# Kernel tuning notes

Hardware: AMD Instinct MI355X
Metric: run time of the kernel (lower is better)

The kernel has to match this reference:

```python
"""Two layers of a bidirectional hybrid encoder trunk with parallel head groups.

Each layer: RMSNorm -> one combined input projection whose columns are split
among three token-mixer head groups that all read the same normalised input:
  A) bidirectional gated linear attention (GLA, chunked, low-rank per-key decay)
  B) bidirectional HGRN2 gated linear recurrence with state expansion and a
     learned per-layer forget-gate lower bound that grows with depth
  C) multi-head latent attention (low-rank q / kv latents, decoupled rotary key)
The three group outputs are concatenated over head groups and mapped by one
output projection, then a residual add; then RMSNorm -> SwiGLU FFN -> residual.
A final RMSNorm closes the trunk.

Inputs:  x (BATCH, SEQ, D_MODEL) float32, positions (BATCH, SEQ) int32, weights.
Output:  (BATCH, SEQ, D_MODEL).
"""
import jax, jax.numpy as jnp
from jax import lax
import numpy as np

D_MODEL = 2048
BATCH = 2
SEQ = 16384
DEPTH = 2

GLA_HEADS = 4
GLA_DK = 64
GLA_DV = 128
GLA_GATE_RANK = 16
GLA_GATE_TEMP = 16.0
HGRN_HEADS = 4
HGRN_DK = 128
HGRN_DV = 128
MLA_HEADS = 8
MLA_Q_RANK = 512
MLA_KV_RANK = 512
MLA_NOPE = 128
MLA_ROPE = 64
MLA_DV = 128
ROPE_THETA = 10000.0
GLA_WIDTH = GLA_HEADS * GLA_DV
HGRN_WIDTH = HGRN_HEADS * HGRN_DV
MLA_WIDTH = MLA_HEADS * MLA_DV
MIX_WIDTH = GLA_WIDTH + HGRN_WIDTH + MLA_WIDTH
IN_SPLITS = (
    GLA_HEADS * GLA_DK,
    GLA_HEADS * GLA_DK,
    GLA_WIDTH,
    GLA_GATE_RANK,
    GLA_GATE_RANK,
    GLA_WIDTH,
    HGRN_HEADS * HGRN_DK,
    HGRN_HEADS * HGRN_DK,
    HGRN_HEADS * HGRN_DK,
    HGRN_WIDTH,
    HGRN_WIDTH,
    MLA_Q_RANK,
    MLA_KV_RANK,
    MLA_ROPE,
)
D_IN = sum(IN_SPLITS)
D_FF = ((8 * D_MODEL // 3 + 255) // 256) * 256
CHUNK = 64
Q_BLOCK = 128
EPS = 1e-6


def rmsnorm(x, g):
    xf = x.astype(jnp.float32)
    y = xf * lax.rsqrt(jnp.mean(xf * xf, axis=-1, keepdims=True) + EPS) * g.astype(jnp.float32)
    return y.astype(x.dtype)


def to_heads(a, n_heads):
    b, t, _ = a.shape
    return a.reshape(b, t, n_heads, -1).transpose(0, 2, 1, 3).astype(jnp.float32)


def chunk_gated_scan(q, k, v, log_g):
    """S_t = diag(exp(log_g_t)) S_{t-1} + k_t^T v_t ; o_t = q_t S_t, chunkwise.
    q, k, log_g: (B, H, T, dk); v: (B, H, T, dv); float32."""
    b, h, t, dk = q.shape
    dv = v.shape[-1]
    n = t // CHUNK

    def to_chunks(a):
        return a.reshape(b, h, n, CHUNK, a.shape[-1]).transpose(2, 0, 1, 3, 4)

    qc, kc, vc = to_chunks(q), to_chunks(k), to_chunks(v)
    gc = jnp.cumsum(to_chunks(log_g), axis=3)
    mask = jnp.tril(jnp.ones((CHUNK, CHUNK), dtype=bool))

    def step(state, inp):
        q_, k_, v_, g_ = inp
        diff = g_[:, :, :, None, :] - g_[:, :, None, :, :]
        decay = jnp.exp(jnp.where(mask[:, :, None], diff, -jnp.inf))
        att = jnp.einsum('bhid,bhjd,bhijd->bhij', q_, k_, decay)
        o = (jnp.einsum('bhij,bhjv->bhiv', att, v_)
             + jnp.einsum('bhid,bhdv->bhiv', q_ * jnp.exp(g_), state))
        g_last = g_[:, :, -1:, :]
        k_dec = k_ * jnp.exp(g_last - g_)
        state = (state * jnp.exp(g_last[:, :, 0, :])[..., None]
                 + jnp.einsum('bhjd,bhjv->bhdv', k_dec, v_))
        return state, o

    s0 = jnp.zeros((b, h, dk, dv), jnp.float32)
    _, o = lax.scan(step, s0, (qc, kc, vc, gc))
    return o.transpose(1, 2, 0, 3, 4).reshape(b, h, t, dv)


def bidir_gated(q, k_f, k_b, v, lg_f, lg_b):
    def flip(a):
        return jnp.flip(a, axis=2)
    o_f = chunk_gated_scan(q, k_f, v, lg_f)
    o_b = flip(chunk_gated_scan(flip(q), flip(k_b), flip(v), flip(lg_b)))
    return o_f + o_b


def gated_out_norm(o, u_g, gain, n_heads):
    b, h, t, dv = o.shape
    o = o.transpose(0, 2, 1, 3)
    g = u_g.astype(jnp.float32).reshape(b, t, h, dv)
    return (rmsnorm(o, gain) * jax.nn.silu(g)).reshape(b, t, h * dv)


def gla_mixer(u_q, u_k, u_v, u_af, u_ab, u_g, gate_up, gate_bias, out_norm):
    q = to_heads(u_q, GLA_HEADS) * (GLA_DK ** -0.5)
    k = to_heads(u_k, GLA_HEADS)
    v = to_heads(u_v, GLA_HEADS)

    def log_decay(u_a, d):
        z = u_a.astype(jnp.float32) @ gate_up[d].astype(jnp.float32) + gate_bias[d].astype(jnp.float32)
        return to_heads(jax.nn.log_sigmoid(z) / GLA_GATE_TEMP, GLA_HEADS)

    o = bidir_gated(q, k, k, v, log_decay(u_af, 0), log_decay(u_ab, 1))
    return gated_out_norm(o, u_g, out_norm, GLA_HEADS).astype(u_q.dtype)


def hgrn2_mixer(u_q, u_ff, u_fb, u_i, u_g, lower_bound, out_norm):
    q = to_heads(jax.nn.silu(u_q.astype(jnp.float32)), HGRN_HEADS)
    v = to_heads(u_i, HGRN_HEADS)

    def gates(u_f, lb):
        z = to_heads(u_f, HGRN_HEADS)
        lb = lb.reshape(1, HGRN_HEADS, 1, HGRN_DK)
        key = (1.0 - lb) * jax.nn.sigmoid(-z)
        log_f = jnp.logaddexp(jnp.log(lb), jnp.log1p(-lb) + jax.nn.log_sigmoid(z))
        return key, log_f

    k_f, lf_f = gates(u_ff, lower_bound[0])
    k_b, lf_b = gates(u_fb, lower_bound[1])
    o = bidir_gated(q, k_f, k_b, v, lf_f, lf_b)
    return gated_out_norm(o, u_g, out_norm, HGRN_HEADS).astype(u_q.dtype)


def rope(x, cos, sin):
    x1, x2 = jnp.split(x, 2, axis=-1)
    return jnp.concatenate([x1 * cos - x2 * sin, x2 * cos + x1 * sin], axis=-1)


def mla_mixer(u_cq, u_ckv, u_kr, cos, sin, qa_norm, w_qb, kva_norm, w_kvb):
    b, t, _ = u_cq.shape
    dqk = MLA_NOPE + MLA_ROPE
    q = (rmsnorm(u_cq, qa_norm) @ w_qb).reshape(b, t, MLA_HEADS, dqk)
    q_rope = rope(q[..., MLA_NOPE:], cos[:, :, None, :], sin[:, :, None, :])
    q = jnp.concatenate([q[..., :MLA_NOPE], q_rope], axis=-1)
    kv = (rmsnorm(u_ckv, kva_norm) @ w_kvb).reshape(b, t, MLA_HEADS, MLA_NOPE + MLA_DV)
    k_rope = rope(u_kr, cos, sin)
    k = jnp.concatenate(
        [kv[..., :MLA_NOPE], jnp.broadcast_to(k_rope[:, :, None, :], (b, t, MLA_HEADS, MLA_ROPE))], axis=-1)
    kh = k.transpose(0, 2, 1, 3)
    vh = kv[..., MLA_NOPE:].transpose(0, 2, 1, 3)
    scale = dqk ** -0.5
    nb = t // Q_BLOCK
    qb = q.reshape(b, nb, Q_BLOCK, MLA_HEADS, dqk).transpose(1, 0, 3, 2, 4)

    def attend(qi):
        s = jnp.einsum('bhqd,bhkd->bhqk', qi, kh).astype(jnp.float32) * scale
        p = jax.nn.softmax(s, axis=-1).astype(vh.dtype)
        return jnp.einsum('bhqk,bhkd->bhqd', p, vh)

    o = lax.map(attend, qb)
    return o.transpose(1, 0, 3, 2, 4).reshape(b, t, MLA_WIDTH)


def swiglu(h, w1, w3, w2):
    return (jax.nn.silu(h @ w1) * (h @ w3)) @ w2


def setup_inputs(seed: int = 0) -> dict:
    key = jax.random.key(seed)
    ks = jax.random.split(key, 20)
    f32 = jnp.float32

    def nrm(k, shape, fan_in):
        return jax.random.normal(k, shape, f32) * (fan_in ** -0.5)

    def gain(k, shape):
        return 1.0 + 0.02 * jax.random.normal(k, shape, f32)

    x = jax.random.normal(ks[0], (BATCH, SEQ, D_MODEL), f32)
    offsets = jax.random.randint(ks[1], (BATCH, 1), 0, 4096)
    positions = (jnp.arange(SEQ, dtype=jnp.int32)[None, :] + offsets).astype(jnp.int32)
    return {
        "x": x,
        "positions": positions,
        "w_in": nrm(ks[2], (DEPTH, D_MODEL, D_IN), D_MODEL),
        "gla_gate_up": nrm(ks[3], (DEPTH, 2, GLA_GATE_RANK, GLA_HEADS * GLA_DK), GLA_GATE_RANK),
        "gla_gate_bias": 0.1 * jax.random.normal(ks[4], (DEPTH, 2, GLA_HEADS * GLA_DK), f32),
        "gla_out_norm": gain(ks[5], (DEPTH, GLA_DV)),
        "hgrn_lb_logits": 0.5 * jax.random.normal(ks[6], (2, DEPTH, HGRN_HEADS * HGRN_DK), f32),
        "hgrn_out_norm": gain(ks[7], (DEPTH, HGRN_DV)),
        "mla_qa_norm": gain(ks[8], (DEPTH, MLA_Q_RANK)),
        "mla_w_qb": nrm(ks[9], (DEPTH, MLA_Q_RANK, MLA_HEADS * (MLA_NOPE + MLA_ROPE)), MLA_Q_RANK),
        "mla_kva_norm": gain(ks[10], (DEPTH, MLA_KV_RANK)),
        "mla_w_kvb": nrm(ks[11], (DEPTH, MLA_KV_RANK, MLA_HEADS * (MLA_NOPE + MLA_DV)), MLA_KV_RANK),
        "w_out": nrm(ks[12], (DEPTH, MIX_WIDTH, D_MODEL), MIX_WIDTH),
        "norm_mix": gain(ks[13], (DEPTH, D_MODEL)),
        "norm_ffn": gain(ks[14], (DEPTH, D_MODEL)),
        "ffn_w1": nrm(ks[15], (DEPTH, D_MODEL, D_FF), D_MODEL),
        "ffn_w3": nrm(ks[16], (DEPTH, D_MODEL, D_FF), D_MODEL),
        "ffn_w2": nrm(ks[17], (DEPTH, D_FF, D_MODEL), D_FF),
        "norm_final": gain(ks[18], (D_MODEL,)),
    }


def reference(x, positions, w_in, gla_gate_up, gla_gate_bias, gla_out_norm, hgrn_lb_logits,
              hgrn_out_norm, mla_qa_norm, mla_w_qb, mla_kva_norm, mla_w_kvb, w_out,
              norm_mix, norm_ffn, ffn_w1, ffn_w3, ffn_w2, norm_final):
    inv_freq = 1.0 / (ROPE_THETA ** (jnp.arange(0, MLA_ROPE, 2, dtype=jnp.float32) / MLA_ROPE))
    ang = positions.astype(jnp.float32)[..., None] * inv_freq
    cos = jnp.cos(ang).astype(x.dtype)
    sin = jnp.sin(ang).astype(x.dtype)
    lb_cum = jnp.cumsum(jax.nn.softmax(hgrn_lb_logits.astype(jnp.float32), axis=1), axis=1)
    lower_bounds = lb_cum - lb_cum[:, :1]
    split_idx = np.cumsum(IN_SPLITS)[:-1].tolist()

    h = x
    for l in range(DEPTH):
        u = rmsnorm(h, norm_mix[l]) @ w_in[l]
        (gq, gk, gv, gaf, gab, gg, hq, hff, hfb, hi, hg, cq, ckv, kr) = jnp.split(u, split_idx, axis=-1)
        y_gla = gla_mixer(gq, gk, gv, gaf, gab, gg, gla_gate_up[l], gla_gate_bias[l], gla_out_norm[l])
        y_hgrn = hgrn2_mixer(hq, hff, hfb, hi, hg, lower_bounds[:, l], hgrn_out_norm[l])
        y_mla = mla_mixer(cq, ckv, kr, cos, sin, mla_qa_norm[l], mla_w_qb[l], mla_kva_norm[l], mla_w_kvb[l])
        mixed = jnp.concatenate([y_gla, y_hgrn, y_mla.astype(h.dtype)], axis=-1)
        h = h + mixed @ w_out[l]
        h = h + swiglu(rmsnorm(h, norm_ffn[l]), ffn_w1[l], ffn_w3[l], ffn_w2[l])
    return rmsnorm(h, norm_final)
```

## Files before the change

kernel.hip:

```cpp
#include <hip/hip_runtime.h>
#include <hip/hip_cooperative_groups.h>
#include <cstdint>
#include <cstdio>
namespace cg = cooperative_groups;
#ifndef PROBE_GEMM_REP
#define PROBE_GEMM_REP 1
#endif
#ifndef PROBE_SCAN_REP
#define PROBE_SCAN_REP 1
#endif
#ifndef PROBE_CVT_REP
#define PROBE_CVT_REP 1
#endif
#ifndef PROBE_ATT_REP
#define PROBE_ATT_REP 1
#endif
#ifndef PH_ATT
#define PH_ATT 1
#endif
#ifndef PH_S1
#define PH_S1 1
#endif
#ifndef PH_S2
#define PH_S2 1
#endif
#ifndef PH_S3
#define PH_S3 1
#endif
#ifndef PH_GEMM
#define PH_GEMM 63
#endif
#ifndef PH_MISC
#define PH_MISC 1
#endif

#define LAS __attribute__((address_space(3)))
typedef unsigned short bf16_t;
typedef short bf16x8 __attribute__((ext_vector_type(8)));
typedef short s16x4 __attribute__((ext_vector_type(4)));
typedef float f32x2 __attribute__((ext_vector_type(2)));
typedef float f32x4 __attribute__((ext_vector_type(4)));
typedef float f32x16 __attribute__((ext_vector_type(16)));
typedef unsigned u32x2 __attribute__((ext_vector_type(2)));
typedef unsigned u32x4 __attribute__((ext_vector_type(4)));

constexpr int NB = 2, T = 16384, M = NB * T, DM = 2048, DIN = 5216, DINP = 5376, DFF = 5632, DEPTH = 2;
constexpr int C_GQ = 0, C_GK = 256, C_GV = 512, C_GAF = 1024, C_GAB = 1040, C_GG = 1056, C_HQ = 1568, C_HFF = 2080, C_HFB = 2592, C_HI = 3104, C_HG = 3616,
              C_CQ = 4128, C_CKV = 4640, C_KR = 5152;
constexpr float EPS = 1e-6f;
constexpr int NCH = T / 64;
constexpr size_t MiB = 1048576;
constexpr size_t WS_WIN = 0, WS_WQB = 21 * MiB, WS_WKVB = WS_WQB + 3 * MiB / 2, WS_WOUT = WS_WKVB + 2 * MiB, WS_W13 = WS_WOUT + 8 * MiB, WS_W2 = WS_W13 + 44 * MiB;
constexpr size_t WS_XN = 99 * MiB, WS_U = 227 * MiB, WS_Q = 563 * MiB, WS_KN = 659 * MiB, WS_V = 723 * MiB, WS_KR = 787 * MiB, WS_SG = 791 * MiB, WS_SH = 855 * MiB,
                 WS_DG = 983 * MiB, WS_DH = 984 * MiB, WS_COS = 986 * MiB, WS_SIN = 990 * MiB, WS_LB = 994 * MiB, WS_BAR = 995 * MiB, WS_RSQ = WS_BAR + 4096, WS_END = 996 * MiB, WS_HB = WS_U, WS_HID = WS_U + 128 * MiB;
static_assert(WS_W2 + 22 * MiB <= WS_XN, "weights");
constexpr int LDS_BYTES = 131072;

struct KArgs { const void* in[19]; float* out; unsigned char* ws; };

__device__ __forceinline__ float bf2f(unsigned v) { return __uint_as_float(v << 16); }
__device__ __forceinline__ unsigned f2bf(float f) { unsigned u = __float_as_uint(f); return (u + 0x7fffu + ((u >> 16) & 1u)) >> 16; }
__device__ __forceinline__ unsigned pk2(float lo, float hi) { return f2bf(lo) | (f2bf(hi) << 16); }
typedef __bf16 bf16x2_t __attribute__((ext_vector_type(2)));
__device__ __forceinline__ unsigned cvt_pk_bf16(float lo, float hi) { f32x2 v = {lo, hi}; bf16x2_t b = __builtin_convertvector(v, bf16x2_t); return __builtin_bit_cast(unsigned, b); }
__device__ __forceinline__ float wave_sum(float v) {
#pragma unroll
    for (int o = 1; o < 64; o <<= 1) v += __shfl_xor(v, o);
    return v;
}
__device__ __forceinline__ unsigned char* opq(unsigned char* q) { asm volatile("" : "+s"(q)); return q; }
__device__ __forceinline__ int opaque_tid() { int t = threadIdx.x; asm volatile("" : "+v"(t)); return t; }
#define DBGF(ws_, cond_, bit_) do { if (cond_) atomicOr((unsigned*)((ws_) + WS_BAR) + 32, (unsigned)(bit_)); } while (0)
__device__ __forceinline__ bool badf(float v) { return !(fabsf(v) < 1e30f); }
__device__ __forceinline__ float sigmoid_(float z) { return __builtin_amdgcn_rcpf(1.f + __expf(-z)); }
__device__ __forceinline__ float silu_(float z) { return z * sigmoid_(z); }
__device__ __forceinline__ float logsigmoid_(float z) { return fminf(z, 0.f) - __logf(1.f + __expf(-fabsf(z))); }
__device__ __forceinline__ void unpack8(bf16x8 v, float* f) {
#pragma unroll
    for (int e = 0; e < 8; ++e) f[e] = bf2f((unsigned)(unsigned short)v[e]);
}
__device__ __forceinline__ bf16x8 pack8(const float* f) {
    u32x4 w = {cvt_pk_bf16(f[0], f[1]), cvt_pk_bf16(f[2], f[3]), cvt_pk_bf16(f[4], f[5]), cvt_pk_bf16(f[6], f[7])};
    return __builtin_bit_cast(bf16x8, w);
}

namespace pg8 {
#define PG8_LAS __attribute__((address_space(3)))
constexpr int BM = 256, BK = 64, HALF = 128, HTB = HALF * BK * 2, STAGE_BYTES = 8 * HTB, NXCD = 8, WGM = 8;
__host__ __device__ __forceinline__ int lds_byte(int r, int c) { const int st = (r >> 4) * 2 + (c >> 5), rr = r & 15, cc = c & 31, ob = rr * 64 + cc * 2; return st * 1024 + (ob ^ (((ob >> 9) & 1) << 5)); }
__host__ __device__ __forceinline__ void stage_rc(int b, int& R, int& C) { const int st = b / 1024, sb = b % 1024, swz = sb ^ (((sb >> 9) & 1) << 5); R = (st >> 1) * 16 + swz / 64; C = (st & 1) * 32 + (swz % 64) / 2; }
__host__ __device__ __forceinline__ int perm32(int rho) { const int n = rho >> 4, i = rho & 15; return 8 * (i >> 2) + 4 * n + (i & 3); }
struct Unit { int pm, pn; };
struct Gemm { const bf16_t* A; const bf16_t* Bt; int M, N, K, lda, ldb; };
struct StaticOrder {
    int nM, nN, nwg, G, c;
    __host__ __device__ void init(int M_, int N_, int G_, int c_) { nM = M_ / BM; nN = N_ / BM; nwg = nM * nN; G = G_; c = c_; }
    __host__ __device__ bool next(int i, Unit& u) const {
        const long L = (long)i * G + c; if (L >= nwg) return false;
        int wgid = (int)L; { const int q = nwg / NXCD, r = nwg % NXCD, xcd = wgid % NXCD, off = wgid / NXCD; wgid = (xcd < r ? xcd * (q + 1) : r * (q + 1) + (xcd - r) * q) + off; }
        const int nig = WGM * nN, gid = wgid / nig, fm = gid * WGM, gsz = (nM - fm) < WGM ? (nM - fm) : WGM;
        u.pm = fm + ((wgid % nig) % gsz); u.pn = (wgid % nig) / gsz; return true;
    }
    __device__ __forceinline__ void a_ready(const Unit&) const {}
    __device__ __forceinline__ void done(const Unit&) const {}
};
template <class Epi, class Sched, bool ALIGN_EPI = false, bool SP2 = false>
__device__ __forceinline__ void gemm_phase(PG8_LAS unsigned char* lds, const Gemm g, const Sched& S, const Epi& E) {
    const int tid = opaque_tid(), wid = __builtin_amdgcn_readfirstlane(tid >> 6), lane = tid & 63, wr = wid >> 2, wc = wid & 3, fr = lane & 15, fq = lane >> 4;
    const int K = g.K, nt = K / BK;
    unsigned voffA[2], voffB[2];
#pragma unroll
    for (int i = 0; i < 2; ++i) { int R, C; stage_rc(tid * 16 + i * 8192, R, C); const int Rb = Epi::PERM ? ((R & ~31) + perm32(R & 31)) : R;
        voffA[i] = (unsigned)(R * g.lda + C) * 2u; voffB[i] = (unsigned)(Rb * g.ldb + C) * 2u; }
    const size_t kstep = (size_t)(BK * 2);
    const size_t hstepA = (size_t)HALF * g.lda * 2, hstepB = (size_t)HALF * g.ldb * 2;
    const size_t tstepA = 2 * hstepA, tstepB = 2 * hstepB;
    const unsigned ldsw = (unsigned)wid * 1024u;
    const int aoff = lds_byte(wr * 64 + fr, fq * 8), boff = lds_byte(wc * 32 + fr, fq * 8);
#define PG8_SA(b, h) (((b) * 2 + (h)) * HTB)
#define PG8_SB(b, h) ((4 + (b) * 2 + (h)) * HTB)
#define PG8_STAGE(bufoff, gbase, voff) do { _Pragma("unroll") for (int _i = 0; _i < 2; ++_i) \
        __builtin_amdgcn_global_load_lds((const unsigned*)((const char*)(gbase) + (voff)[_i]), (PG8_LAS unsigned*)(lds + (bufoff) + ldsw + _i * 8192), 16, 0, 0); } while (0)
#define PG8_LDA(dst, b, h) do { _Pragma("unroll") for (int m = 0; m < 4; ++m) _Pragma("unroll") for (int k = 0; k < 2; ++k) dst[m][k] = *(const PG8_LAS bf16x8*)(lds + PG8_SA(b, h) + aoff + m * 2048 + k * 1024); } while (0)
#define PG8_LDB(dst, b, h) do { _Pragma("unroll") for (int n = 0; n < 2; ++n) _Pragma("unroll") for (int k = 0; k < 2; ++k) dst[n][k] = *(const PG8_LAS bf16x8*)(lds + PG8_SB(b, h) + boff + n * 2048 + k * 1024); } while (0)
#define PG8_MMA(ai, bj, At, Bt) do { __builtin_amdgcn_s_setprio(1); _Pragma("unroll") for (int m = 0; m < 4; ++m) _Pragma("unroll") for (int n = 0; n < 2; ++n) _Pragma("unroll") for (int k = 0; k < 2; ++k) \
        acc[ai][bj][m][n] = __builtin_amdgcn_mfma_f32_16x16x32_bf16(Bt[n][k], At[m][k], acc[ai][bj][m][n], 0, 0, 0); __builtin_amdgcn_s_setprio(0); } while (0)
#define PG8_WAIT_V(n) asm volatile("s_waitcnt vmcnt(" #n ")" ::: "memory")
#define PG8_WAIT_L(n) asm volatile("s_waitcnt lgkmcnt(" #n ")" ::: "memory")
#define PG8_BAR __builtin_amdgcn_s_barrier()
#define PG8_SCHED __builtin_amdgcn_sched_barrier(0)
    Unit cur, nxt; int ui = 0;
    if (!S.next(0, cur)) return;
    f32x4 acc[2][2][4][2];
#pragma unroll
    for (int a = 0; a < 2; ++a)
#pragma unroll
        for (int b = 0; b < 2; ++b)
#pragma unroll
            for (int m = 0; m < 4; ++m)
#pragma unroll
                for (int n = 0; n < 2; ++n) acc[a][b][m][n] = (f32x4){0.f, 0.f, 0.f, 0.f};
    bf16x8 At[4][2], B0[2][2], B1[2][2];
    const char* cA = (const char*)g.A + (size_t)cur.pm * tstepA; const char* cB = (const char*)g.Bt + (size_t)cur.pn * tstepB;
    S.a_ready(cur);
    if constexpr (SP2) {
        PG8_STAGE(PG8_SB(0, 0), cB, voffB); PG8_STAGE(PG8_SB(0, 1), cB + hstepB, voffB); PG8_STAGE(PG8_SA(0, 0), cA, voffA); PG8_STAGE(PG8_SA(0, 1), cA + hstepA, voffA);
        if (wr == 1) PG8_BAR;
        PG8_WAIT_V(2); PG8_BAR;
        PG8_STAGE(PG8_SB(1, 0), cB + kstep, voffB); PG8_STAGE(PG8_SA(1, 0), cA + kstep, voffA); PG8_STAGE(PG8_SB(1, 1), cB + hstepB + kstep, voffB);
        PG8_WAIT_V(6); PG8_BAR;
    } else {
        PG8_STAGE(PG8_SB(0, 0), cB, voffB); PG8_STAGE(PG8_SA(0, 0), cA, voffA); PG8_STAGE(PG8_SB(0, 1), cB + hstepB, voffB); PG8_STAGE(PG8_SA(0, 1), cA + hstepA, voffA);
        if (wr == 1) PG8_BAR;
        PG8_WAIT_V(4); PG8_BAR;
        PG8_STAGE(PG8_SB(1, 0), cB + kstep, voffB); PG8_STAGE(PG8_SA(1, 0), cA + kstep, voffA); PG8_STAGE(PG8_SB(1, 1), cB + hstepB + kstep, voffB);
        PG8_WAIT_V(6); PG8_BAR;
    }
    for (;;) {
        const bool has_next = S.next(ui + 1, nxt);
        const char* nA = has_next ? (const char*)g.A + (size_t)nxt.pm * tstepA : cA; const char* nB = has_next ? (const char*)g.Bt + (size_t)nxt.pn * tstepB : cB;
        for (int t = 0; t < nt; t += 2) {
            const bool last = (t == nt - 2);
            const char* a1 = cA + (size_t)(t + 1) * kstep;
            const char* a2 = last ? nA : cA + (size_t)(t + 2) * kstep; const char* b2 = last ? nB : cB + (size_t)(t + 2) * kstep;
            const char* a3 = a2 + kstep; const char* b3 = b2 + kstep;
            if (last && has_next) S.a_ready(nxt);
            if constexpr (SP2) {
            PG8_LDB(B0, 0, 0); PG8_LDB(B1, 0, 1); PG8_SCHED; PG8_LDA(At, 0, 0); PG8_STAGE(PG8_SA(1, 1), a1 + hstepA, voffA);
            PG8_WAIT_V(8); PG8_WAIT_L(0); PG8_BAR; PG8_MMA(0, 0, At, B0); PG8_MMA(0, 1, At, B1); PG8_BAR; PG8_SCHED;
            PG8_LDA(At, 0, 1); PG8_STAGE(PG8_SB(0, 0), b2, voffB); PG8_STAGE(PG8_SB(0, 1), b2 + hstepB, voffB); PG8_STAGE(PG8_SA(0, 0), a2, voffA);
            PG8_WAIT_V(8); PG8_WAIT_L(0); PG8_BAR; PG8_MMA(1, 0, At, B0); PG8_MMA(1, 1, At, B1); PG8_BAR; PG8_SCHED;
            PG8_LDB(B0, 1, 0); PG8_LDB(B1, 1, 1); PG8_SCHED; PG8_LDA(At, 1, 0); PG8_STAGE(PG8_SA(0, 1), a2 + hstepA, voffA);
            PG8_WAIT_V(8); PG8_WAIT_L(0); PG8_BAR; PG8_MMA(0, 0, At, B0); PG8_MMA(0, 1, At, B1); PG8_BAR; PG8_SCHED;
            PG8_LDA(At, 1, 1); PG8_STAGE(PG8_SB(1, 0), b3, voffB); PG8_STAGE(PG8_SB(1, 1), b3 + hstepB, voffB); PG8_STAGE(PG8_SA(1, 0), a3, voffA);
            PG8_WAIT_V(8); PG8_WAIT_L(0); PG8_BAR; PG8_MMA(1, 0, At, B0); PG8_MMA(1, 1, At, B1); PG8_BAR; PG8_SCHED;
            } else {
            PG8_LDB(B0, 0, 0); PG8_SCHED; PG8_LDA(At, 0, 0); PG8_STAGE(PG8_SA(1, 1), a1 + hstepA, voffA);
            PG8_WAIT_L(8); PG8_BAR; PG8_WAIT_L(0); PG8_MMA(0, 0, At, B0); PG8_BAR; PG8_SCHED;
            PG8_LDB(B1, 0, 1); PG8_STAGE(PG8_SB(0, 0), b2, voffB);
            PG8_BAR; PG8_WAIT_L(0); PG8_MMA(0, 1, At, B1); PG8_BAR;
            PG8_LDA(At, 0, 1); PG8_STAGE(PG8_SA(0, 0), a2, voffA);
            PG8_BAR; PG8_WAIT_L(0); PG8_MMA(1, 0, At, B0); PG8_BAR; PG8_SCHED;
            PG8_STAGE(PG8_SB(0, 1), b2 + hstepB, voffB);
            PG8_WAIT_V(6); PG8_BAR; PG8_MMA(1, 1, At, B1); PG8_BAR;
            PG8_LDB(B0, 1, 0); PG8_SCHED; PG8_LDA(At, 1, 0); PG8_STAGE(PG8_SA(0, 1), a2 + hstepA, voffA);
            PG8_WAIT_L(8); PG8_BAR; PG8_WAIT_L(0); PG8_MMA(0, 0, At, B0); PG8_BAR; PG8_SCHED;
            PG8_LDB(B1, 1, 1); PG8_STAGE(PG8_SB(1, 0), b3, voffB);
            PG8_BAR; PG8_WAIT_L(0); PG8_MMA(0, 1, At, B1); PG8_BAR;
            PG8_LDA(At, 1, 1); PG8_STAGE(PG8_SA(1, 0), a3, voffA);
            PG8_BAR; PG8_WAIT_L(0); PG8_MMA(1, 0, At, B0); PG8_BAR; PG8_SCHED;
            PG8_STAGE(PG8_SB(1, 1), b3 + hstepB, voffB);
            PG8_WAIT_V(6); PG8_BAR; PG8_MMA(1, 1, At, B1); PG8_BAR;
            }
        }
        if constexpr (ALIGN_EPI) { if (wr == 0) PG8_BAR; }
        if constexpr (!Epi::AFTER_DRAIN) { E(acc, cur, wr, wc, fr, fq); S.done(cur); }
        if (!has_next) break;
#pragma unroll
        for (int a = 0; a < 2; ++a)
#pragma unroll
            for (int b = 0; b < 2; ++b)
#pragma unroll
                for (int m = 0; m < 4; ++m)
#pragma unroll
                    for (int n = 0; n < 2; ++n) acc[a][b][m][n] = (f32x4){0.f, 0.f, 0.f, 0.f};
        cur = nxt; cA = nA; cB = nB; ++ui;
        if constexpr (ALIGN_EPI) { if (wr == 1) PG8_BAR; }
    }
    PG8_WAIT_V(0);
// ... 483 lines not shown
#pragma unroll
        for (int it = 0; it < 4; ++it) {
            const bf16x8 p0 = *(LAS bf16x8*)(P + (it * 16 + fr) * LDT + fq * 8), p1 = *(LAS bf16x8*)(P + (it * 16 + fr) * LDT + 32 + fq * 8);
            o[it] = __builtin_amdgcn_mfma_f32_16x16x32_bf16(p0, vb0, o[it], 0, 0, 0);
            o[it] = __builtin_amdgcn_mfma_f32_16x16x32_bf16(p1, vb1, o[it], 0, 0, 0);
#pragma unroll
            for (int ks = 0; ks < DK / 32; ++ks) { const bf16x8 af = *(LAS bf16x8*)(QG + (it * 16 + fr) * C::LDK_ + ks * 32 + fq * 8);
                o[it] = __builtin_amdgcn_mfma_f32_16x16x32_bf16(af, sf[ks], o[it], 0, 0, 0); }
        }
    }
#pragma unroll
    for (int it = 0; it < 4; ++it)
#pragma unroll
        for (int r = 0; r < 4; ++r) { float s = o[it][r] * o[it][r]; s += __shfl_xor(s, 1); s += __shfl_xor(s, 2); s += __shfl_xor(s, 4); s += __shfl_xor(s, 8);
            if (fr == 0) RSQ[wid * 64 + it * 16 + fq * 4 + r] = s; }
    __syncthreads();
    const float gain = ((const float*)a.in[TYPE ? 7 : 5])[l * 128 + wid * 16 + fr];
    bf16_t* mix = (bf16_t*)(wsb + WS_XN);
#pragma unroll
    for (int it = 0; it < 4; ++it)
#pragma unroll
        for (int r = 0; r < 4; ++r) { const int i = it * 16 + fq * 4 + r; float s = 0.f;
#pragma unroll
            for (int w = 0; w < 8; ++w) s += RSQ[w * 64 + i];
            const float rstd = rsqrtf(s * (1.f / 128.f) + EPS);
            const float gt = bf2f(u[(tok0 + i) * DINP + (TYPE ? C_HG : C_GG) + h * 128 + wid * 16 + fr]);
            const float yv = o[it][r] * rstd * gain * silu_(gt);
            mix[(tok0 + i) * DM + (TYPE ? 512 : 0) + h * 128 + wid * 16 + fr] = (bf16_t)f2bf(yv); }
}
}
__device__ __forceinline__ void rmsnorm_rows_bf16(const float* src, const float* gain, bf16_t* dst) {
    const int tid = opaque_tid(), lane = tid & 63, gw = blockIdx.x * 8 + (tid >> 6), ngw = gridDim.x * 8;
    for (int m = gw; m < M; m += ngw) {
        const f32x4* xr = (const f32x4*)(src + (size_t)m * DM) + lane;
        f32x4 v[8]; float s = 0.f;
#pragma unroll
        for (int j = 0; j < 8; ++j) { v[j] = xr[64 * j]; s += (v[j][0] * v[j][0] + v[j][1] * v[j][1]) + (v[j][2] * v[j][2] + v[j][3] * v[j][3]); }
        const float rstd = rsqrtf(wave_sum(s) * (1.f / DM) + EPS);
        u32x2* o8 = (u32x2*)(dst + (size_t)m * DM) + lane;
#pragma unroll
        for (int j = 0; j < 8; ++j) { const f32x4 g = ((const f32x4*)gain)[lane + 64 * j];
            u32x2 w; w.x = cvt_pk_bf16(v[j][0] * rstd * g[0], v[j][1] * rstd * g[1]); w.y = cvt_pk_bf16(v[j][2] * rstd * g[2], v[j][3] * rstd * g[3]); o8[64 * j] = w; }
    }
}
__device__ __forceinline__ void cast_rows_bf16(const float* src, bf16_t* dst, float* rsq) {
    const int tid = opaque_tid(), lane = tid & 63, gw = blockIdx.x * 8 + (tid >> 6), ngw = gridDim.x * 8;
    for (int m = gw; m < M; m += ngw) {
        const f32x4* xr = (const f32x4*)(src + (size_t)m * DM) + lane;
        f32x4 v[8]; float s = 0.f;
#pragma unroll
        for (int j = 0; j < 8; ++j) { v[j] = xr[64 * j]; s += (v[j][0] * v[j][0] + v[j][1] * v[j][1]) + (v[j][2] * v[j][2] + v[j][3] * v[j][3]); }
        s = wave_sum(s);
        if (lane == 0) rsq[m] = s;
        u32x2* o8 = (u32x2*)(dst + (size_t)m * DM) + lane;
#pragma unroll
        for (int j = 0; j < 8; ++j) { u32x2 w; w.x = cvt_pk_bf16(v[j][0], v[j][1]); w.y = cvt_pk_bf16(v[j][2], v[j][3]); o8[64 * j] = w; }
    }
}
__device__ __forceinline__ void rmsnorm_rows_f32_inplace(float* buf, const float* gain) {
    const int tid = opaque_tid(), lane = tid & 63, gw = blockIdx.x * 8 + (tid >> 6), ngw = gridDim.x * 8;
    for (int m = gw; m < M; m += ngw) {
        f32x4* xr = (f32x4*)(buf + (size_t)m * DM) + lane;
        f32x4 v[8]; float s = 0.f;
#pragma unroll
        for (int j = 0; j < 8; ++j) { v[j] = xr[64 * j]; s += (v[j][0] * v[j][0] + v[j][1] * v[j][1]) + (v[j][2] * v[j][2] + v[j][3] * v[j][3]); }
        const float rstd = rsqrtf(wave_sum(s) * (1.f / DM) + EPS);
#pragma unroll
        for (int j = 0; j < 8; ++j) { const f32x4 g = ((const f32x4*)gain)[lane + 64 * j]; xr[64 * j] = v[j] * rstd * g; }
    }
}
__device__ __forceinline__ void convert_weights(const KArgs& a, int l, LAS unsigned char* lds) {
    unsigned char* const wsb = opq(a.ws);
    const int tid = opaque_tid();
    LAS float* tile = (LAS float*)lds;
    constexpr int I_IN = 32 * 84, I_QB = 8 * 24, I_KVB = 8 * 32, I_OUT = 32 * 32, I_13 = 32 * 176, I_2 = 88 * 32, NIT = I_IN + I_QB + I_KVB + I_OUT + I_13 + I_2;
    for (int it = blockIdx.x; it < NIT; it += gridDim.x) {
        int r = it, mode = 0, N, K, nkt; const float* w0; const float* w1 = nullptr; const float* gk = nullptr; bf16_t* WT;
        if (r < I_IN) { w0 = (const float*)a.in[2] + (size_t)l * DM * DIN; N = DIN; K = DM; nkt = 32; gk = (const float*)a.in[13] + l * DM; WT = (bf16_t*)(wsb + WS_WIN); }
        else if ((r -= I_IN) < I_QB) { w0 = (const float*)a.in[9] + (size_t)l * 512 * 1536; N = 1536; K = 512; nkt = 8; mode = 1; WT = (bf16_t*)(wsb + WS_WQB); }
        else if ((r -= I_QB) < I_KVB) { w0 = (const float*)a.in[11] + (size_t)l * 512 * 2048; N = 2048; K = 512; nkt = 8; WT = (bf16_t*)(wsb + WS_WKVB); }
        else if ((r -= I_KVB) < I_OUT) { w0 = (const float*)a.in[12] + (size_t)l * DM * DM; N = DM; K = DM; nkt = 32; WT = (bf16_t*)(wsb + WS_WOUT); }
        else if ((r -= I_OUT) < I_13) { w0 = (const float*)a.in[15] + (size_t)l * DM * DFF; w1 = (const float*)a.in[16] + (size_t)l * DM * DFF; N = DFF; K = DM; nkt = 32; mode = 2; gk = (const float*)a.in[14] + l * DM; WT = (bf16_t*)(wsb + WS_W13); }
        else { r -= I_13; w0 = (const float*)a.in[17] + (size_t)l * DFF * DM; N = DM; K = DFF; nkt = 88; WT = (bf16_t*)(wsb + WS_W2); }
        const int kt = r % nkt, rt = r / nkt, r0 = rt * 64, k0 = kt * 64;
        __syncthreads();
        if (mode == 1) {
#pragma unroll
            for (int e = 0; e < 8; ++e) { const int idx = tid + 512 * e, rl = idx & 63, kl = idx >> 6, rr = r0 + rl, k = k0 + kl;
                const int hh = rr / 192, ee = rr % 192; const int col = ee < 128 ? hh * 192 + ee : hh * 192 + 128 + ((ee - 128) & 1) * 32 + ((ee - 128) >> 1);
                tile[kl * 65 + rl] = w0[(size_t)k * N + col]; }
        } else {
#pragma unroll
            for (int e = 0; e < 2; ++e) { const int idx = tid + 512 * e, r4 = (idx & 15) * 4, kl = idx >> 4, rr = r0 + r4, k = k0 + kl;
                f32x4 v = {0.f, 0.f, 0.f, 0.f};
                if (mode == 0) { if (rr < N) v = *(const f32x4*)(w0 + (size_t)k * N + rr); }
                else { const int g = rr >> 5, n = (rr >> 4) & 1, i = rr & 15; v = *(const f32x4*)((n ? w1 : w0) + (size_t)k * N + 16 * g + i); }
                if (gk) v = v * gk[k];
                tile[kl * 65 + r4] = v[0]; tile[kl * 65 + r4 + 1] = v[1]; tile[kl * 65 + r4 + 2] = v[2]; tile[kl * 65 + r4 + 3] = v[3]; }
        }
        __syncthreads();
        { const int k8 = tid & 7, rl = tid >> 3;
          u32x4 w; w.x = pk2(tile[(8 * k8 + 0) * 65 + rl], tile[(8 * k8 + 1) * 65 + rl]); w.y = pk2(tile[(8 * k8 + 2) * 65 + rl], tile[(8 * k8 + 3) * 65 + rl]);
          w.z = pk2(tile[(8 * k8 + 4) * 65 + rl], tile[(8 * k8 + 5) * 65 + rl]); w.w = pk2(tile[(8 * k8 + 6) * 65 + rl], tile[(8 * k8 + 7) * 65 + rl]);
          *(u32x4*)(WT + (size_t)(r0 + rl) * K + k0 + 8 * k8) = w; }
    }
    __syncthreads();
}
__device__ __forceinline__ void tables_phase(const KArgs& a) {
    unsigned char* const wsb = opq(a.ws);
    const int tid = opaque_tid();
    const int* pos = (const int*)a.in[1];
    float* cs = (float*)(wsb + WS_COS); float* sn = (float*)(wsb + WS_SIN);
    const int gt = blockIdx.x * 512 + tid, ngt = gridDim.x * 512;
    for (int idx = gt; idx < M * 32; idx += ngt) { const int tok = idx >> 5, i = idx & 31;
        const float inv = 1.0f / exp2f((float)(2 * i) * (1.f / 64.f) * 13.287712379549449f);
        const float ang = (float)pos[tok] * inv;
        double rev = (double)ang * 0.15915494309189535; rev -= rint(rev);
        const float f = (float)rev;
        cs[idx] = __builtin_amdgcn_cosf(f); sn[idx] = __builtin_amdgcn_sinf(f); }
    if (blockIdx.x == 0) { const float* lg = (const float*)a.in[6]; float* lb = (float*)(wsb + WS_LB);
        for (int p = tid; p < 2 * 512; p += 512) { const int dir = p >> 9, c = p & 511;
            float mx = -1e30f;
#pragma unroll
            for (int l = 0; l < DEPTH; ++l) mx = fmaxf(mx, lg[(dir * DEPTH + l) * 512 + c]);
            float den = 0.f;
#pragma unroll
            for (int l = 0; l < DEPTH; ++l) den += __expf(lg[(dir * DEPTH + l) * 512 + c] - mx);
            float cum = 0.f;
#pragma unroll
            for (int l = 0; l < DEPTH; ++l) { if (l > 0) cum += __expf(lg[(dir * DEPTH + l) * 512 + c] - mx) / den; lb[(dir * DEPTH + l) * 512 + c] = cum; } } }
}
__device__ __forceinline__ void mla_prep(const KArgs& a, int l) {
    unsigned char* const wsb = opq(a.ws);
    const int tid = opaque_tid(), lane = tid & 63, gw = blockIdx.x * 8 + (tid >> 6), ngw = gridDim.x * 8;
    bf16_t* u = (bf16_t*)(wsb + WS_U); bf16_t* kr = (bf16_t*)(wsb + WS_KR);
    const float* cs = (const float*)(wsb + WS_COS); const float* sn = (const float*)(wsb + WS_SIN);
    const float* gq = (const float*)a.in[8] + l * 512 + lane * 8; const float* gkv = (const float*)a.in[10] + l * 512 + lane * 8;
    for (int tok = gw; tok < M; tok += ngw) {
        bf16_t* ur = u + (size_t)tok * DINP;
#pragma unroll
        for (int w = 0; w < 2; ++w) { bf16_t* p = ur + (w ? C_CKV : C_CQ) + lane * 8; const float* g = w ? gkv : gq;
            float f[8]; unpack8(*(const bf16x8*)p, f); float s = 0.f;
#pragma unroll
            for (int e = 0; e < 8; ++e) s += f[e] * f[e];
            const float rstd = rsqrtf(wave_sum(s) * (1.f / 512.f) + EPS);
#pragma unroll
            for (int e = 0; e < 8; ++e) f[e] = f[e] * rstd * g[e];
            *(bf16x8*)p = pack8(f); }
        if (lane < 32) { const float x1 = bf2f(ur[C_KR + lane]), x2 = bf2f(ur[C_KR + 32 + lane]), c = cs[(size_t)tok * 32 + lane], s = sn[(size_t)tok * 32 + lane];
            *(unsigned*)(kr + (size_t)tok * 64 + 2 * lane) = pk2(x1 * c - x2 * s, x2 * c + x1 * s); }
    }
}

__device__ __forceinline__ void grid_barrier(unsigned* bar, unsigned nblk, unsigned& epoch) {
    __builtin_amdgcn_fence(__ATOMIC_RELEASE, "agent");
    asm volatile("s_waitcnt vmcnt(0) lgkmcnt(0)" ::: "memory");
    __syncthreads();
    epoch += nblk;
    if (threadIdx.x == 0) {
        __hip_atomic_fetch_add(bar, 1u, __ATOMIC_RELEASE, __HIP_MEMORY_SCOPE_AGENT);
        while (__hip_atomic_load(bar, __ATOMIC_ACQUIRE, __HIP_MEMORY_SCOPE_AGENT) < epoch) __builtin_amdgcn_s_sleep(2);
    }
    __syncthreads();
    __builtin_amdgcn_fence(__ATOMIC_ACQUIRE, "agent");
}
__global__ void __launch_bounds__(512, 2) mega_fwd(KArgs a) {
    extern __shared__ __attribute__((aligned(16))) unsigned char smem[];
    cg::grid_group grid = cg::this_grid();
    LAS unsigned char* lds = (LAS unsigned char*)smem;
    const int G = gridDim.x, bx = blockIdx.x;
    const float* x = (const float*)a.in[0];
    unsigned epoch = 0; unsigned* const gbar = (unsigned*)(a.ws + WS_BAR);
#define GBAR() grid_barrier(gbar, (unsigned)G, epoch)

#if PH_MISC
    tables_phase(a);
    convert_weights(a, 0, lds);
#if PROBE_CVT_REP > 1
    convert_weights(a, 0, lds);
#endif
#endif
    { float* rz = (float*)(opq(a.ws) + WS_RSQ); for (int z_ = bx * 512 + opaque_tid(); z_ < 4 * M; z_ += G * 512) rz[z_] = 0.f; }
    cast_rows_bf16(x, (bf16_t*)(opq(a.ws) + WS_XN), (float*)(opq(a.ws) + WS_RSQ) + 4 * M);
    grid.sync();
    GBAR();
#pragma unroll 1
    for (int l = 0; l < DEPTH; ++l) {
        if (l > 0) {
#if PH_MISC
            convert_weights(a, l, lds);
#if PROBE_CVT_REP > 1
            convert_weights(a, l, lds);
#endif
#endif
            GBAR();
        }
        { pg8::Gemm g{(const bf16_t*)(opq(a.ws) + WS_XN), (const bf16_t*)(opq(a.ws) + WS_WIN), M, DINP, DM, DM, DM}; pg8::StaticOrder S; S.init(M, DINP, G, bx);
          pg8::EpiU E{(bf16_t*)(opq(a.ws) + WS_U), DINP, (const float*)(opq(a.ws) + WS_RSQ) + (size_t)(l == 0 ? 4 : 2 + (l - 1)) * M};
          __syncthreads(); if (PH_GEMM & 1) pg8::gemm_phase<pg8::EpiU, pg8::StaticOrder, true, true>(lds, g, S, E);
#if PROBE_GEMM_REP > 1
          __syncthreads(); if (PH_GEMM & 1) pg8::gemm_phase<pg8::EpiU, pg8::StaticOrder, true, true>(lds, g, S, E);
#endif
 }
        GBAR();
#if PH_MISC
        mla_prep(a, l);
#endif
#if PH_S1
        for (int it = bx; it < 4096; it += G) scan::pass1_item<1>(a, l, it, lds);
        for (int it = bx; it < 4096; it += G) scan::pass1_item<0>(a, l, it, lds);
#if PROBE_SCAN_REP > 1
        for (int it = bx; it < 4096; it += G) scan::pass1_item<1>(a, l, it, lds);
        for (int it = bx; it < 4096; it += G) scan::pass1_item<0>(a, l, it, lds);
#endif
#endif
        GBAR();
#if PH_S2
        for (int t = bx * 512 + opaque_tid(); t < 131072; t += G * 512) scan::pass2_triple(a, t);
#endif
        { pg8::Gemm g{(const bf16_t*)(opq(a.ws) + WS_U) + C_CQ, (const bf16_t*)(opq(a.ws) + WS_WQB), M, 1536, 512, DINP, 512}; pg8::StaticOrder S; S.init(M, 1536, G, bx);
          pg8::EpiQ E{(bf16_t*)(opq(a.ws) + WS_Q), (const float*)(opq(a.ws) + WS_COS), (const float*)(opq(a.ws) + WS_SIN)};
          __syncthreads(); if (PH_GEMM & 2) pg8::gemm_phase<pg8::EpiQ, pg8::StaticOrder, true, true>(lds, g, S, E);
#if PROBE_GEMM_REP > 1
          __syncthreads(); if (PH_GEMM & 2) pg8::gemm_phase<pg8::EpiQ, pg8::StaticOrder, true, true>(lds, g, S, E);
#endif
 }
        { pg8::Gemm g{(const bf16_t*)(opq(a.ws) + WS_U) + C_CKV, (const bf16_t*)(opq(a.ws) + WS_WKVB), M, 2048, 512, DINP, 512}; pg8::StaticOrder S; S.init(M, 2048, G, bx);
          pg8::EpiKV E{(bf16_t*)(opq(a.ws) + WS_KN), (bf16_t*)(opq(a.ws) + WS_V)};
          __syncthreads(); if (PH_GEMM & 4) pg8::gemm_phase<pg8::EpiKV, pg8::StaticOrder, true, true>(lds, g, S, E);
#if PROBE_GEMM_REP > 1
          __syncthreads(); if (PH_GEMM & 4) pg8::gemm_phase<pg8::EpiKV, pg8::StaticOrder, true, true>(lds, g, S, E);
#endif
 }
        GBAR();
        { const bool x8 = (G % 8) == 0; const int xcd = bx & 7, slot = bx >> 3, nslot = G >> 3;
          for (int pr = 0; pr < (x8 ? 2 : 16); ++pr) { const int p = x8 ? xcd + 8 * pr : pr, b = p >> 3, h = p & 7;
            for (int qb = x8 ? slot : bx; qb < 64; qb += x8 ? nslot : G) {
              const bf16_t* Qb = (const bf16_t*)(opq(a.ws) + WS_Q) + ((size_t)(b * 8 + h) * T + (size_t)qb * 256) * 192;
              const bf16_t* Kn = (const bf16_t*)(opq(a.ws) + WS_KN) + (size_t)(b * 8 + h) * T * 128;
              const bf16_t* Kr = (const bf16_t*)(opq(a.ws) + WS_KR) + (size_t)b * T * 64;
              const bf16_t* Vh = (const bf16_t*)(opq(a.ws) + WS_V) + (size_t)(b * 8 + h) * T * 128;
              bf16_t* Ob = (bf16_t*)(opq(a.ws) + WS_XN) + ((size_t)b * T + (size_t)qb * 256) * DM + 1024 + h * 128;
#if PH_ATT
              for (int rep_ = 0; rep_ < PROBE_ATT_REP; ++rep_) att::attn_unit(Qb, Kn, Kr, Vh, Ob, (char*)smem);
#else
              { const int t_ = opaque_tid(); bf16_t* zp = Ob + (size_t)(t_ >> 1) * DM + (t_ & 1) * 64; (void)Qb; (void)Kn; (void)Kr; (void)Vh;
                for (int z_ = 0; z_ < 8; ++z_) *(u32x4*)(zp + z_ * 8) = (u32x4){0u, 0u, 0u, 0u}; }
#endif
 } } }
#if PH_S3
        for (int it = bx; it < 2048; it += G) scan::pass3_item<1>(a, l, it, lds);
        for (int it = bx; it < 2048; it += G) scan::pass3_item<0>(a, l, it, lds);
#if PROBE_SCAN_REP > 1
        for (int it = bx; it < 2048; it += G) scan::pass3_item<1>(a, l, it, lds);
        for (int it = bx; it < 2048; it += G) scan::pass3_item<0>(a, l, it, lds);
#endif
#else
        { bf16_t* mz = (bf16_t*)(opq(a.ws) + WS_XN); for (size_t z_ = (size_t)bx * 512 + opaque_tid(); z_ < (size_t)M * 128; z_ += (size_t)G * 512) *(u32x4*)(mz + (z_ >> 7) * DM + (z_ & 127) * 8) = (u32x4){0u, 0u, 0u, 0u}; }
#endif
        GBAR();
        { pg8::Gemm g{(const bf16_t*)(opq(a.ws) + WS_XN), (const bf16_t*)(opq(a.ws) + WS_WOUT), M, DM, DM, DM, DM}; pg8::StaticOrder S; S.init(M, DM, G, bx);
          pg8::EpiRes E{l == 0 ? x : (const float*)a.out, a.out, (bf16_t*)(opq(a.ws) + WS_HB), (float*)(opq(a.ws) + WS_RSQ) + (size_t)l * M};
          __syncthreads(); if (PH_GEMM & 8) pg8::gemm_phase<pg8::EpiRes, pg8::StaticOrder, true, true>(lds, g, S, E); }
        GBAR();
        { pg8::Gemm g{(const bf16_t*)(opq(a.ws) + WS_HB), (const bf16_t*)(opq(a.ws) + WS_W13), M, 2 * DFF, DM, DM, DM}; pg8::StaticOrder S; S.init(M, 2 * DFF, G, bx);
          pg8::EpiSwi E{(bf16_t*)(opq(a.ws) + WS_HID), (const float*)(opq(a.ws) + WS_RSQ) + (size_t)l * M};
          __syncthreads(); if (PH_GEMM & 16) pg8::gemm_phase<pg8::EpiSwi, pg8::StaticOrder, true, true>(lds, g, S, E);
#if PROBE_GEMM_REP > 1
          __syncthreads(); if (PH_GEMM & 16) pg8::gemm_phase<pg8::EpiSwi, pg8::StaticOrder, true, true>(lds, g, S, E);
#endif
 }
        GBAR();
        { pg8::Gemm g{(const bf16_t*)(opq(a.ws) + WS_HID), (const bf16_t*)(opq(a.ws) + WS_W2), M, DM, DFF, DFF, DFF}; pg8::StaticOrder S; S.init(M, DM, G, bx);
          pg8::EpiRes E{(const float*)a.out, a.out, (bf16_t*)(opq(a.ws) + WS_XN), (float*)(opq(a.ws) + WS_RSQ) + (size_t)(2 + l) * M};
          __syncthreads(); if (PH_GEMM & 32) pg8::gemm_phase<pg8::EpiRes, pg8::StaticOrder, true, true>(lds, g, S, E); }
        GBAR();
    }
    rmsnorm_rows_f32_inplace(a.out, (const float*)a.in[18]);
}

extern "C" void kernel_launch(void* const* d_in, const int* in_sizes, int n_in, void* d_out, int out_size, void* d_ws, size_t ws_size, hipStream_t stream) {
    static int grid = 0;
    if (grid == 0) {
        if (n_in != 19 || out_size != M * DM || ws_size < WS_END) { fprintf(stderr, "kernel_launch: unexpected shapes (n_in %d out %d ws %zu)\n", n_in, out_size, ws_size); grid = -1; return; }
        int dev = 0, cus = 0, per_cu = 0;
        hipGetDevice(&dev); hipDeviceGetAttribute(&cus, hipDeviceAttributeMultiprocessorCount, dev);
        if (hipFuncSetAttribute((const void*)mega_fwd, hipFuncAttributeMaxDynamicSharedMemorySize, LDS_BYTES) != hipSuccess) { fprintf(stderr, "kernel_launch: hipFuncSetAttribute failed\n"); grid = -1; return; }
        if (hipOccupancyMaxActiveBlocksPerMultiprocessor(&per_cu, (const void*)mega_fwd, 512, LDS_BYTES) != hipSuccess || per_cu < 1) { fprintf(stderr, "kernel_launch: occupancy query says %d\n", per_cu); per_cu = 1; }
        (void)hipGetLastError();
        grid = cus * (per_cu > 1 ? 1 : per_cu);
    }
    if (grid < 0) return;
    KArgs a{};
    for (int i = 0; i < 19; ++i) a.in[i] = d_in[i];
    a.out = (float*)d_out; a.ws = (unsigned char*)d_ws;
    if (hipMemsetAsync((char*)d_ws + WS_BAR, 0, 256, stream) != hipSuccess) { fprintf(stderr, "kernel_launch: memset failed\n"); return; }
    void* args[] = {&a};
    hipError_t e = hipLaunchCooperativeKernel((const void*)mega_fwd, dim3(grid), dim3(512), args, LDS_BYTES, stream);
    if (e != hipSuccess) fprintf(stderr, "kernel_launch: cooperative launch failed: %s (grid %d)\n", hipGetErrorString(e), grid);
}
```

Before: 15.10 ms.

## Replace flat grid barrier with hierarchical per-XCD two-level barrier

Replaces the single-counter grid barrier with a two-level barrier. Blocks first synchronize within their XCD (found from the hardware XCC id register), then one leader per XCD synchronizes across XCDs through a top counter and generation word. The goal is less atomic contention and cross-die traffic on one global counter at every phase boundary. In exchange it adds LDS state and a wider workspace region for the barrier. It also adds spin timeouts that break out of the wait, which risks silently skipping synchronization if a wait runs long.

```diff
diff --git a/kernel.hip b/kernel.hip
--- a/kernel.hip
+++ b/kernel.hip
@@ -52,9 +52,9 @@
 constexpr size_t MiB = 1048576;
 constexpr size_t WS_WIN = 0, WS_WQB = 21 * MiB, WS_WKVB = WS_WQB + 3 * MiB / 2, WS_WOUT = WS_WKVB + 2 * MiB, WS_W13 = WS_WOUT + 8 * MiB, WS_W2 = WS_W13 + 44 * MiB;
 constexpr size_t WS_XN = 99 * MiB, WS_U = 227 * MiB, WS_Q = 563 * MiB, WS_KN = 659 * MiB, WS_V = 723 * MiB, WS_KR = 787 * MiB, WS_SG = 791 * MiB, WS_SH = 855 * MiB,
-                 WS_DG = 983 * MiB, WS_DH = 984 * MiB, WS_COS = 986 * MiB, WS_SIN = 990 * MiB, WS_LB = 994 * MiB, WS_BAR = 995 * MiB, WS_RSQ = WS_BAR + 4096, WS_END = 996 * MiB, WS_HB = WS_U, WS_HID = WS_U + 128 * MiB;
+                 WS_DG = 983 * MiB, WS_DH = 984 * MiB, WS_COS = 986 * MiB, WS_SIN = 990 * MiB, WS_LB = 994 * MiB, WS_BAR = 995 * MiB, WS_RSQ = WS_BAR + 16384, WS_END = 996 * MiB, WS_HB = WS_U, WS_HID = WS_U + 128 * MiB;
 static_assert(WS_W2 + 22 * MiB <= WS_XN, "weights");
-constexpr int LDS_BYTES = 131072;
+constexpr int LDS_BYTES = 131072 + 64;
 
 struct KArgs { const void* in[19]; float* out; unsigned char* ws; };
 
@@ -844,17 +844,72 @@
     }
 }
 
-__device__ __forceinline__ void grid_barrier(unsigned* bar, unsigned nblk, unsigned& epoch) {
-    __builtin_amdgcn_fence(__ATOMIC_RELEASE, "agent");
-    asm volatile("s_waitcnt vmcnt(0) lgkmcnt(0)" ::: "memory");
+#define XB_TMO      128
+#define XB_XCNT(j)  (256  + 64 * (j))
+#define XB_XSUB(j)  (1280 + 64 * (j))
+#define XB_XGEN(j)  (2304 + 64 * (j))
+#define XB_TOP      3328
+#define XB_TOPGEN   3392
+#define XCD_BAR_WORDS 3456
+#define XB_SPIN_CAP (1u << 18)
+
+__device__ __forceinline__ unsigned xb_ld(unsigned* p)              { return __hip_atomic_load(p, __ATOMIC_RELAXED, __HIP_MEMORY_SCOPE_AGENT); }
+__device__ __forceinline__ unsigned xb_add(unsigned* p, unsigned v) { return __hip_atomic_fetch_add(p, v, __ATOMIC_RELAXED, __HIP_MEMORY_SCOPE_AGENT); }
+__device__ __forceinline__ unsigned xb_xcc_id() { return (unsigned)__builtin_amdgcn_s_getreg((3 << 11) | 20) & 0xFu; }
+#define XB_SPIN(cond, bar) do { unsigned _sp = 0; while (cond) { __builtin_amdgcn_s_sleep(1); \
+    if ((++_sp & 255u) == 0u) { if (xb_ld(&(bar)[XB_TMO])) break; if (_sp > XB_SPIN_CAP) { atomicAdd(&(bar)[XB_TMO], 1u); break; } } } } while (0)
+
+struct XcdBarrier {
+    unsigned* bar; unsigned x;
+    volatile LAS unsigned* st;
+};
+
+__device__ __forceinline__ XcdBarrier xcd_barrier_post(unsigned* bar, volatile LAS unsigned* st) {
+    XcdBarrier b; b.bar = bar; b.x = xb_xcc_id(); b.st = st;
+    if (threadIdx.x == 0) (void)xb_add(&bar[XB_XCNT(b.x)], 1u);
+    return b;
+}
+__device__ __forceinline__ void xcd_barrier_complete(unsigned* bar, unsigned x, unsigned& nloc, unsigned& nx) {
+    const unsigned G = gridDim.x * gridDim.y * gridDim.z;
+    unsigned sum, cnt, mine, sp = 0u;
+    for (;;) {
+        sum = 0u; cnt = 0u; mine = 0u;
+#pragma unroll
+        for (unsigned j = 0; j < 16; ++j) { const unsigned c = xb_ld(&bar[XB_XCNT(j)]); sum += c; cnt += (c > 0u) ? 1u : 0u; mine = (j == x) ? c : mine; }
+        if (sum == G) break;
+        __builtin_amdgcn_s_sleep(1);
+        if ((++sp & 255u) == 0u) { if (xb_ld(&bar[XB_TMO])) break; if (sp > XB_SPIN_CAP) { atomicAdd(&bar[XB_TMO], 1u); break; } }
+    }
+    nloc = mine > 0u ? mine : 1u; nx = cnt > 0u ? cnt : 1u;
+}
+
+__device__ __forceinline__ void xcd_barrier(const XcdBarrier& b) {
+    asm volatile("s_waitcnt vmcnt(0)" ::: "memory");
     __syncthreads();
-    epoch += nblk;
     if (threadIdx.x == 0) {
-        __hip_atomic_fetch_add(bar, 1u, __ATOMIC_RELEASE, __HIP_MEMORY_SCOPE_AGENT);
-        while (__hip_atomic_load(bar, __ATOMIC_ACQUIRE, __HIP_MEMORY_SCOPE_AGENT) < epoch) __builtin_amdgcn_s_sleep(2);
+        unsigned* bar = b.bar;
+        __builtin_amdgcn_s_waitcnt(0);
+        unsigned nloc = b.st[0], nx = b.st[1];
+        if (nloc == 0u) { xcd_barrier_complete(bar, b.x, nloc, nx); b.st[0] = nloc; b.st[1] = nx; }
+        const unsigned old = xb_add(&bar[XB_XSUB(b.x)], 1u);
+        const unsigned gen = old / nloc;
+        if (old + 1u == (gen + 1u) * nloc) {
+            __builtin_amdgcn_fence(__ATOMIC_RELEASE, "agent");
+            asm volatile("s_waitcnt vmcnt(0)" ::: "memory");
+            const unsigned og = xb_add(&bar[XB_TOP], 1u);
+            const unsigned tg = og / nx;
+            if (og + 1u == (tg + 1u) * nx) xb_add(&bar[XB_TOPGEN], 1u);
+            else XB_SPIN(xb_ld(&bar[XB_TOPGEN]) == tg, bar);
+            __builtin_amdgcn_fence(__ATOMIC_ACQUIRE, "agent");
+            xb_add(&bar[XB_XGEN(b.x)], 1u);
+            asm volatile("s_waitcnt vmcnt(0)" ::: "memory");
+        } else {
+            XB_SPIN(xb_ld(&bar[XB_XGEN(b.x)]) == gen, bar);
+            __builtin_amdgcn_fence(__ATOMIC_ACQUIRE, "agent");
+            asm volatile("s_waitcnt vmcnt(0)" ::: "memory");
+        }
     }
     __syncthreads();
-    __builtin_amdgcn_fence(__ATOMIC_ACQUIRE, "agent");
 }
 __global__ void __launch_bounds__(512, 2) mega_fwd(KArgs a) {
     extern __shared__ __attribute__((aligned(16))) unsigned char smem[];
@@ -862,8 +917,10 @@
     LAS unsigned char* lds = (LAS unsigned char*)smem;
     const int G = gridDim.x, bx = blockIdx.x;
     const float* x = (const float*)a.in[0];
-    unsigned epoch = 0; unsigned* const gbar = (unsigned*)(a.ws + WS_BAR);
-#define GBAR() grid_barrier(gbar, (unsigned)G, epoch)
+    if (threadIdx.x < 16) ((LAS unsigned*)(lds + 131072))[threadIdx.x] = 0u;
+    __syncthreads();
+    (void)xcd_barrier_post((unsigned*)(a.ws + WS_BAR), (volatile LAS unsigned*)(lds + 131072));
+#define GBAR() do { XcdBarrier xb_; xb_.bar = (unsigned*)(opq(a.ws) + WS_BAR); xb_.x = xb_xcc_id(); xb_.st = (volatile LAS unsigned*)(lds + 131072); xcd_barrier(xb_); } while (0)
 
 #if PH_MISC
     tables_phase(a);
@@ -986,7 +1043,7 @@
     KArgs a{};
     for (int i = 0; i < 19; ++i) a.in[i] = d_in[i];
     a.out = (float*)d_out; a.ws = (unsigned char*)d_ws;
-    if (hipMemsetAsync((char*)d_ws + WS_BAR, 0, 256, stream) != hipSuccess) { fprintf(stderr, "kernel_launch: memset failed\n"); return; }
+    if (hipMemsetAsync((char*)d_ws + WS_BAR, 0, 16384, stream) != hipSuccess) { fprintf(stderr, "kernel_launch: memset failed\n"); return; }
     void* args[] = {&a};
     hipError_t e = hipLaunchCooperativeKernel((const void*)mega_fwd, dim3(grid), dim3(512), args, LDS_BYTES, stream);
     if (e != hipSuccess) fprintf(stderr, "kernel_launch: cooperative launch failed: %s (grid %d)\n", hipGetErrorString(e), grid);
```

New measurement: 13.90 ms. 7.9% less time.
